# Kernel optimization log

Measured on AMD Instinct MI355X. Metric: run time of the kernel, lower is better.

## Reference

```python
"""Two layers of a chunk-causal hybrid encoder trunk (Griffin-style gated parallel branches).

Each layer: h = RMSNorm(x); one combined input projection of h is split into four branches of
width 512 (4 heads x 128 each):
  A  DSA-style sparse attention: lightweight indexer I[t,s] = sum_h w[t,h] relu(q_idx[t,h].k_idx[s]),
     top-k admissible keys per query (k = min(256, L/4)), gathered, softmax attention with QK-norm, NoPE.
  B  RetNet retention, chunkwise-recurrent form, multi-scale per-head decay, rotary relative phase.
  C  HGRN2 gated linear recurrence with state expansion and a per-layer forget-gate lower bound.
  M  cross-attention (4 heads, QK-norm) into 256 memory tokens.
Each branch output is multiplied by a SiLU gate path of its own width, projected to D_MODEL,
scaled by a per-channel sigmoid gate from h, summed over branches, then one output projection
is added to the residual stream.

Inputs: x (BATCH, SEQ, D_MODEL), mem (BATCH, 256, D_MODEL), per-layer parameters stacked on a
leading DEPTH axis. Output: (BATCH, SEQ, D_MODEL).
"""
import jax
import jax.numpy as jnp
from jax import lax

D_MODEL = 2048
BATCH = 4
SEQ = 4096
DEPTH = 2

CHUNK = 64
N_MEM = 256
N_BRANCH = 4
BRANCH_WIDTH = D_MODEL // 4
HEAD_DIM = 128
N_HEADS = BRANCH_WIDTH // HEAD_DIM
IDX_HEADS = 8
IDX_DIM = 64
TOPK_MAX = 256
Q_BLOCK = 128
ROPE_BASE = 10000.0
EPS = 1e-6
W = BRANCH_WIDTH
SPLIT_SIZES = (W, W, W, W, IDX_HEADS * IDX_DIM, IDX_DIM, IDX_HEADS,
               W, W, W, W,
               W, W, W, W,
               W, W,
               N_BRANCH * D_MODEL)
IN_WIDTH = sum(SPLIT_SIZES)


def rms_norm(x, g):
    xf = x.astype(jnp.float32)
    y = xf * lax.rsqrt(jnp.mean(xf * xf, axis=-1, keepdims=True) + EPS)
    return (y * g.astype(jnp.float32)).astype(x.dtype)


def head_rms_norm(t, g):
    tf = t.astype(jnp.float32)
    y = tf * lax.rsqrt(jnp.mean(tf * tf, axis=-1, keepdims=True) + EPS)
    return (y * g.astype(jnp.float32)).astype(t.dtype)


def split_cols(u):
    parts = []
    off = 0
    for n in SPLIT_SIZES:
        parts.append(u[..., off:off + n])
        off += n
    return parts


def rope_tables(seq):
    inv = ROPE_BASE ** (-jnp.arange(0, HEAD_DIM, 2, dtype=jnp.float32) / HEAD_DIM)
    ang = jnp.arange(seq, dtype=jnp.float32)[:, None] * inv[None, :]
    return jnp.cos(ang), jnp.sin(ang)


def rope(t, cos, sin):
    half = HEAD_DIM // 2
    t1 = t[..., :half].astype(jnp.float32)
    t2 = t[..., half:].astype(jnp.float32)
    c, s = cos[:, None, :], sin[:, None, :]
    return jnp.concatenate([t1 * c - t2 * s, t1 * s + t2 * c], axis=-1).astype(t.dtype)


def sparse_index_attention(q, k, v, qi, ki, wi):
    B, S, H, Dh = q.shape
    n_sel = min(TOPK_MAX, S // 4)
    nb = S // Q_BLOCK
    key_chunk = jnp.arange(S) // CHUNK

    def to_blocks(t):
        return jnp.moveaxis(t.reshape(B, nb, Q_BLOCK, *t.shape[2:]), 1, 0)

    def block(args):
        start, qb, qib, wib = args
        q_chunk = (start + jnp.arange(Q_BLOCK)) // CHUNK
        visible = key_chunk[None, :] <= q_chunk[:, None]
        rel = jax.nn.relu(jnp.einsum('bqhd,bsd->bqhs', qib, ki).astype(jnp.float32) * IDX_DIM ** -0.5)
        score = jnp.einsum('bqh,bqhs->bqs', wib.astype(jnp.float32) * IDX_HEADS ** -0.5, rel)
        score = jnp.where(visible[None], score, -jnp.inf)
        _, sel = lax.top_k(score, n_sel)
        sel_ok = key_chunk[sel] <= q_chunk[None, :, None]
        ks = jax.vmap(lambda kk, ii: kk[ii])(k, sel)
        vs = jax.vmap(lambda vv, ii: vv[ii])(v, sel)
        logits = jnp.einsum('bqhd,bqkhd->bhqk', qb, ks).astype(jnp.float32) * HEAD_DIM ** -0.5
        logits = jnp.where(sel_ok[:, None], logits, -jnp.inf)
        p = jax.nn.softmax(logits, axis=-1).astype(vs.dtype)
        return jnp.einsum('bhqk,bqkhd->bqhd', p, vs)

    starts = jnp.arange(nb) * Q_BLOCK
    out = lax.map(block, (starts, to_blocks(q), to_blocks(qi), to_blocks(wi)))
    return jnp.moveaxis(out, 0, 1).reshape(B, S, H, Dh)


def retention(q, k, v):
    B, S, H, d = q.shape
    nc = S // CHUNK
    q = q.astype(jnp.float32).reshape(B, nc, CHUNK, H, d)
    k = k.astype(jnp.float32).reshape(B, nc, CHUNK, H, d)
    v = v.astype(jnp.float32).reshape(B, nc, CHUNK, H, d)
    log_g = jnp.log1p(-jnp.exp2(-5.0 - jnp.arange(H, dtype=jnp.float32)))
    pos = jnp.arange(CHUNK, dtype=jnp.float32)
    intra = jnp.exp(log_g[:, None, None] * jnp.abs(pos[:, None] - pos[None, :]))
    s = jnp.einsum('bnchd,bnehd->bnhce', q, k) * intra
    o_intra = jnp.einsum('bnhce,bnehd->bnchd', s, v)
    k_dec = k * jnp.exp(log_g[None, :] * (CHUNK - 1 - pos)[:, None])[:, :, None]
    kv = jnp.einsum('bnehd,bnehv->nbhdv', k_dec, v)
    chunk_decay = jnp.exp(log_g * CHUNK)[None, :, None, None]

    def step(state, kv_n):
        return chunk_decay * state + kv_n, state

    _, s_prev = lax.scan(step, jnp.zeros_like(kv[0]), kv)
    q_dec = q * jnp.exp(log_g[None, :] * (pos + 1.0)[:, None])[:, :, None]
    o_inter = jnp.einsum('bnchd,nbhdv->bnchv', q_dec, s_prev)
    return (o_intra + o_inter).reshape(B, S, H, d)


def hgrn2(f, i, q):
    B, S, H, d = q.shape
    nc = S // CHUNK
    f = f.astype(jnp.float32).reshape(B, nc, CHUNK, H, d)
    i = i.astype(jnp.float32).reshape(B, nc, CHUNK, H, d)
    q = q.astype(jnp.float32).reshape(B, nc, CHUNK, H, d)
    kin = 1.0 - f

    def tmaj(t):
        return jnp.moveaxis(t, 2, 0)

    def step(state, inp):
        f_t, k_t, i_t, q_t = inp
        state = f_t[..., None] * state + k_t[..., None] * i_t[..., None, :]
        return state, jnp.einsum('bnhd,bnhdv->bnhv', q_t, state)

    s0 = jnp.zeros((B, nc, H, d, d), jnp.float32)
    s_local, o_intra = lax.scan(step, s0, (tmaj(f), tmaj(kin), tmaj(i), tmaj(q)))
    o_intra = jnp.moveaxis(o_intra, 0, 2)
    cum = jnp.cumsum(jnp.log(f), axis=2)
    chunk_decay = jnp.exp(cum[:, :, -1])

    def cstep(state, inp):
        dec, sl = inp
        return dec[..., None] * state + sl, state

    _, s_prev = lax.scan(cstep, jnp.zeros((B, H, d, d), jnp.float32),
                         (jnp.moveaxis(chunk_decay, 1, 0), jnp.moveaxis(s_local, 1, 0)))
    o_inter = jnp.einsum('bnchd,nbhdv->bnchv', q * jnp.exp(cum), s_prev)
    return (o_intra + o_inter).reshape(B, S, H, d)


def memory_attention(q, mk, mv):
    logits = jnp.einsum('bshd,bmhd->bhsm', q, mk).astype(jnp.float32) * HEAD_DIM ** -0.5
    p = jax.nn.softmax(logits, axis=-1).astype(mv.dtype)
    return jnp.einsum('bhsm,bmhd->bshd', p, mv)


def hybrid_layer(x, mem, norm_g, w_in, qk_g, ret_g, hgrn_g, lb, w_mem_kv, w_branch, w_out, cos, sin):
    B, S, _ = x.shape
    dt = x.dtype
    h = rms_norm(x, norm_g)
    u = h @ w_in
    (a_q, a_k, a_v, a_z, a_qi, a_ki, a_wi,
     b_q, b_k, b_v, b_z,
     c_f, c_i, c_q, c_z,
     m_q, m_z, gates) = split_cols(u)

    def heads(t):
        return t.reshape(t.shape[0], t.shape[1], N_HEADS, HEAD_DIM)

    y_a = sparse_index_attention(head_rms_norm(heads(a_q), qk_g[0]), head_rms_norm(heads(a_k), qk_g[1]),
                                 heads(a_v), a_qi.reshape(B, S, IDX_HEADS, IDX_DIM), a_ki, a_wi)
    y_b = retention(rope(heads(b_q), cos, sin), rope(heads(b_k), cos, sin) * HEAD_DIM ** -0.5, heads(b_v))
    y_b = head_rms_norm(y_b, ret_g)
    f = lb + (1.0 - lb) * jax.nn.sigmoid(heads(c_f).astype(jnp.float32))
    y_c = head_rms_norm(hgrn2(f, heads(c_i), heads(c_q)), hgrn_g)
    mkv = mem @ w_mem_kv
    m_k, m_v = mkv[..., :W], mkv[..., W:]
    y_m = memory_attention(head_rms_norm(heads(m_q), qk_g[2]), head_rms_norm(heads(m_k), qk_g[3]), heads(m_v))

    gate_all = gates.reshape(B, S, N_BRANCH, D_MODEL)
    merged = jnp.zeros_like(x)
    for n, (y, z) in enumerate(((y_a, a_z), (y_b, b_z), (y_c, c_z), (y_m, m_z))):
        branch = y.reshape(B, S, W).astype(dt) * jax.nn.silu(z)
        merged = merged + jax.nn.sigmoid(gate_all[:, :, n]) * (branch @ w_branch[n])
    return x + merged @ w_out


def setup_inputs(seed: int = 0) -> dict:
    key = jax.random.key(seed)
    ks = jax.random.split(key, 12)
    x = jax.random.normal(ks[0], (BATCH, SEQ, D_MODEL), jnp.float32)
    mem = jax.random.normal(ks[1], (BATCH, N_MEM, D_MODEL), jnp.float32)
    norm_g = 1.0 + 0.02 * jax.random.normal(ks[2], (DEPTH, D_MODEL), jnp.float32)
    w_in = jax.random.normal(ks[3], (DEPTH, D_MODEL, IN_WIDTH), jnp.float32) * D_MODEL ** -0.5
    qk_norm_g = 1.0 + 0.02 * jax.random.normal(ks[4], (DEPTH, 4, HEAD_DIM), jnp.float32)
    ret_norm_g = 1.0 + 0.02 * jax.random.normal(ks[5], (DEPTH, N_HEADS, HEAD_DIM), jnp.float32)
    hgrn_norm_g = 1.0 + 0.02 * jax.random.normal(ks[6], (DEPTH, N_HEADS, HEAD_DIM), jnp.float32)
    lb_logits = 0.5 * jax.random.normal(ks[7], (DEPTH, N_HEADS, HEAD_DIM), jnp.float32)
    w_mem_kv = jax.random.normal(ks[8], (DEPTH, D_MODEL, 2 * W), jnp.float32) * D_MODEL ** -0.5
    w_branch = jax.random.normal(ks[9], (DEPTH, N_BRANCH, W, D_MODEL), jnp.float32) * W ** -0.5
    w_out = jax.random.normal(ks[10], (DEPTH, D_MODEL, D_MODEL), jnp.float32) * D_MODEL ** -0.5
    return {'x': x, 'mem': mem, 'norm_g': norm_g, 'w_in': w_in, 'qk_norm_g': qk_norm_g,
            'ret_norm_g': ret_norm_g, 'hgrn_norm_g': hgrn_norm_g, 'lb_logits': lb_logits,
            'w_mem_kv': w_mem_kv, 'w_branch': w_branch, 'w_out': w_out}


def reference(x, mem, norm_g, w_in, qk_norm_g, ret_norm_g, hgrn_norm_g, lb_logits, w_mem_kv, w_branch, w_out):
    seq = x.shape[1]
    p = jax.nn.softmax(lb_logits.astype(jnp.float32), axis=0)
    lower_bounds = jnp.cumsum(p, axis=0) - p[0:1]
    cos, sin = rope_tables(seq)
    for l in range(DEPTH):
        x = hybrid_layer(x, mem, norm_g[l], w_in[l], qk_norm_g[l], ret_norm_g[l], hgrn_norm_g[l],
                         lower_bounds[l], w_mem_kv[l], w_branch[l], w_out[l], cos, sin)
    return x
```

## Files before the change

### kernel.hip

```cpp
#include <hip/hip_runtime.h>
#include <hip/hip_cooperative_groups.h>
#include <cstdio>
namespace cg = cooperative_groups;

#ifndef PHMASK
#define PHMASK 127
#endif
#ifndef P2SEL
#define P2SEL 7
#endif
#ifndef MULTI_LAUNCH
#define MULTI_LAUNCH 0
#endif

#define DI __device__ __forceinline__
#define LAS __attribute__((address_space(3)))
typedef unsigned short bf16_t;
typedef short bf16x8 __attribute__((ext_vector_type(8)));
typedef short s16x4 __attribute__((ext_vector_type(4)));
typedef float f32x4 __attribute__((ext_vector_type(4)));
typedef float f32x16 __attribute__((ext_vector_type(16)));
typedef unsigned u32x4 __attribute__((ext_vector_type(4)));
typedef unsigned u32x2 __attribute__((ext_vector_type(2)));
typedef unsigned long long u64;
// ... 134 lines not shown
            PG8_LDB(B1, 1, 1); PG8_STAGE(PG8_SB(1, 0), b3, voffB);
            PG8_BAR; PG8_WAIT_L(0); PG8_MMA(0, 1, At, B1); PG8_BAR;
            PG8_LDA(At, 1, 1); PG8_STAGE(PG8_SA(1, 0), a3, voffA);
            PG8_BAR; PG8_WAIT_L(0); PG8_MMA(1, 0, At, B0); PG8_BAR; PG8_SCHED;
            PG8_STAGE(PG8_SB(1, 1), b3 + hstepB, voffB);
            PG8_WAIT_V(6); PG8_BAR; PG8_MMA(1, 1, At, B1); PG8_BAR;
            if (Hook::ON) { PG8_SCHED; HK(acc, cur, t, wr, wc, fr, fq); PG8_SCHED; }
        }
        E(acc, cur, wr, wc, fr, fq);
        if (!has_next) break;
#pragma unroll
        for (int a = 0; a < 2; ++a)
#pragma unroll
            for (int b = 0; b < 2; ++b)
#pragma unroll
                for (int m = 0; m < 4; ++m)
#pragma unroll
                    for (int n = 0; n < 2; ++n) acc[a][b][m][n] = (f32x4){0.f, 0.f, 0.f, 0.f};
        cur = nxt; cA = nA; cB = nB; ++ui;
    }
    PG8_WAIT_V(0);
    if (wr == 0) PG8_BAR;
    PG8_BAR;
#undef PG8_SA
#undef PG8_SB
#undef PG8_STAGE
#undef PG8_LDA
#undef PG8_LDB
#undef PG8_MMA
#undef PG8_WAIT_V
#undef PG8_WAIT_L
#undef PG8_BAR
#undef PG8_SCHED
}

struct EpiBf16 {
    static constexpr bool PERM = true;
    bf16_t* O; int ldc; int sig_pn;
    DI void operator()(const f32x4 (&acc)[2][2][4][2], const Unit& u, int wr, int wc, int fr, int fq) const {
        const int row0 = u.pm * BM + wr * 64 + fr, col0 = u.pn * BM + wc * 32 + 8 * fq;
        const bool sg = u.pn >= sig_pn;
#pragma unroll
        for (int ai = 0; ai < 2; ++ai)
#pragma unroll
            for (int m = 0; m < 4; ++m) { bf16_t* rowp = O + (size_t)(row0 + ai * HALF + m * 16) * ldc + col0;
#pragma unroll
                for (int bj = 0; bj < 2; ++bj) { f32x4 v0 = acc[ai][bj][m][0], v1 = acc[ai][bj][m][1];
                    if (sg) {
#pragma unroll
                        for (int j = 0; j < 4; ++j) { v0[j] = sigmoidf_(v0[j]); v1[j] = sigmoidf_(v1[j]); } }
                    u32x4 w; w.x = pk2(v0[0], v0[1]); w.y = pk2(v0[2], v0[3]); w.z = pk2(v1[0], v1[1]); w.w = pk2(v1[2], v1[3]);
                    *(u32x4*)(rowp + bj * HALF) = w; }
                __builtin_amdgcn_sched_barrier(0); }
    }
};
struct EpiGateRatio {
    static constexpr bool PERM = false;
    bf16_t* U;
    DI void operator()(const f32x4 (&acc)[2][2][4][2], const Unit& u, int wr, int wc, int fr, int fq) const {
        const int row0 = u.pm * BM + wr * 64 + fr, c0 = u.pn * 64 + 16 * wc + 4 * fq;
#pragma unroll
        for (int ai = 0; ai < 2; ++ai)
#pragma unroll
            for (int m = 0; m < 4; ++m) { bf16_t* rowp = U + (size_t)(row0 + ai * HALF + m * 16) * LDU + G_OFF + c0;
                float r0[4], r1[4], r2[4], g3[4];
#pragma unroll
                for (int j = 0; j < 4; ++j) { const float e0 = __expf(-acc[ai][0][m][0][j]), e1 = __expf(-acc[ai][0][m][1][j]), e2 = __expf(-acc[ai][1][m][0][j]), e3 = __expf(-acc[ai][1][m][1][j]);
                    const float i0 = __builtin_amdgcn_rcpf(1.0f + e0), i1 = __builtin_amdgcn_rcpf(1.0f + e1), i2 = __builtin_amdgcn_rcpf(1.0f + e2), i3 = __builtin_amdgcn_rcpf(1.0f + e3);
                    r0[j] = (1.0f + e1) * i0; r1[j] = (1.0f + e2) * i1; r2[j] = (1.0f + e3) * i2; g3[j] = i3; }
                u32x2 w;
                w.x = pk2(r0[0], r0[1]); w.y = pk2(r0[2], r0[3]); *(u32x2*)(rowp) = w;
                w.x = pk2(r1[0], r1[1]); w.y = pk2(r1[2], r1[3]); *(u32x2*)(rowp + 2048) = w;
                w.x = pk2(r2[0], r2[1]); w.y = pk2(r2[2], r2[3]); *(u32x2*)(rowp + 4096) = w;
                w.x = pk2(g3[0], g3[1]); w.y = pk2(g3[2], g3[3]); *(u32x2*)(rowp + 6144) = w;
                __builtin_amdgcn_sched_barrier(0); }
    }
};
struct HookGate {
    static constexpr bool ON = true;
    const bf16_t* U;
    DI void operator()(f32x4 (&acc)[2][2][4][2], const Unit& u, int t, int wr, int wc, int fr, int fq) const {
        if ((t & 7) != 6 || t >= 24) return;
        const int seg = t >> 3;
        int row0 = u.pm * BM + wr * 64 + fr, col0 = u.pn * BM + wc * 32 + 4 * fq;
        asm volatile("" : "+v"(row0), "+v"(col0));
#pragma unroll
        for (int ai = 0; ai < 2; ++ai) {
            u32x2 ga[4][4];
#pragma unroll
            for (int m = 0; m < 4; ++m) { const bf16_t* gp = U + (size_t)(row0 + ai * HALF + m * 16) * LDU + G_OFF + seg * 2048 + col0;
#pragma unroll
                for (int bj = 0; bj < 2; ++bj)
#pragma unroll
                    for (int n = 0; n < 2; ++n) ga[m][bj * 2 + n] = *(const u32x2*)(gp + bj * HALF + n * 16); }
#pragma unroll
            for (int m = 0; m < 4; ++m)
#pragma unroll
                for (int bj = 0; bj < 2; ++bj)
#pragma unroll
                    for (int n = 0; n < 2; ++n) { const u32x2 a = ga[m][bj * 2 + n];
                        f32x4& v = acc[ai][bj][m][n];
                        v[0] *= lo16(a.x); v[1] *= hi16(a.x); v[2] *= lo16(a.y); v[3] *= hi16(a.y); }
            __builtin_amdgcn_sched_barrier(0); }
    }
};
struct EpiMerged {
    static constexpr bool PERM = false;
    bf16_t* Mb; const bf16_t* U;
    DI void operator()(const f32x4 (&acc)[2][2][4][2], const Unit& u, int wr, int wc, int fr, int fq) const {
        const int row0 = u.pm * BM + wr * 64 + fr, col0 = u.pn * BM + wc * 32 + 4 * fq;
#pragma unroll
        for (int ai = 0; ai < 2; ++ai) {
            u32x2 gw[4][4];
#pragma unroll
            for (int m = 0; m < 4; ++m) { const size_t row = (size_t)(row0 + ai * HALF + m * 16);
#pragma unroll
                for (int bj = 0; bj < 2; ++bj)
#pragma unroll
                    for (int n = 0; n < 2; ++n) gw[m][bj * 2 + n] = *(const u32x2*)(U + row * LDU + G_OFF + 3 * 2048 + col0 + bj * HALF + n * 16); }
#pragma unroll
            for (int m = 0; m < 4; ++m) { const size_t row = (size_t)(row0 + ai * HALF + m * 16);
#pragma unroll
                for (int bj = 0; bj < 2; ++bj)
#pragma unroll
                    for (int n = 0; n < 2; ++n) { const int col = col0 + bj * HALF + n * 16; const u32x2 g = gw[m][bj * 2 + n];
                        const f32x4 v = acc[ai][bj][m][n];
                        u32x2 w; w.x = pk2(v[0] * lo16(g.x), v[1] * hi16(g.x)); w.y = pk2(v[2] * lo16(g.y), v[3] * hi16(g.y));
                        *(u32x2*)(Mb + row * 2048 + col) = w; } }
            __builtin_amdgcn_sched_barrier(0); }
    }
};
struct EpiOut {
    static constexpr bool PERM = false;
    const float* xin; float* out;
    DI void operator()(const f32x4 (&acc)[2][2][4][2], const Unit& u, int wr, int wc, int fr, int fq) const {
        const int row0 = u.pm * BM + wr * 64 + fr, col0 = u.pn * BM + wc * 32 + 4 * fq;
#pragma unroll
        for (int ai = 0; ai < 2; ++ai) {
            f32x4 xv[4][4];
#pragma unroll
            for (int m = 0; m < 4; ++m) { const size_t row = (size_t)(row0 + ai * HALF + m * 16);
#pragma unroll
                for (int bj = 0; bj < 2; ++bj)
#pragma unroll
                    for (int n = 0; n < 2; ++n) xv[m][bj * 2 + n] = *(const f32x4*)(xin + row * 2048 + col0 + bj * HALF + n * 16); }
#pragma unroll
            for (int m = 0; m < 4; ++m) { const size_t row = (size_t)(row0 + ai * HALF + m * 16);
#pragma unroll
                for (int bj = 0; bj < 2; ++bj)
#pragma unroll
                    for (int n = 0; n < 2; ++n) *(f32x4*)(out + row * 2048 + col0 + bj * HALF + n * 16) = xv[m][bj * 2 + n] + acc[ai][bj][m][n]; }
            __builtin_amdgcn_sched_barrier(0); }
    }
};
}

DI void tr_tile(const int tid, bf16_t* sT, const float* __restrict__ src, int ld_src, int k0, int n0, bf16_t* __restrict__ dst, int ld_dst, int koff, bool winmap) {
    const int n4 = (tid & 31) * 4, kb = tid >> 5;
    const int n = n0 + n4; int sc = n;
    if (winmap) {
        if (n < G_OFF) sc = (n < 2632) ? n : (n < 2816 ? -1 : n - 184);
        else {
            const int t = n - G_OFF, tc = t & 255, bj = tc >> 7, wc = (tc >> 5) & 3, n1 = (tc >> 4) & 1, fq = (tc >> 2) & 3;
            sc = (G_OFF - 184) + (2 * bj + n1) * 2048 + 64 * (t >> 8) + 16 * wc + 4 * fq; }
    }
    f32x4 v[4];
#pragma unroll
    for (int i = 0; i < 4; ++i) v[i] = (sc >= 0) ? *(const f32x4*)(src + (size_t)(k0 + i * 16 + kb) * ld_src + sc) : (f32x4){0.f, 0.f, 0.f, 0.f};
#pragma unroll
    for (int i = 0; i < 4; ++i)
#pragma unroll
        for (int e = 0; e < 4; ++e) sT[(n4 + e) * 66 + i * 16 + kb] = f2bf(v[i][e]);
    __syncthreads();
#pragma unroll
    for (int h = 0; h < 2; ++h) { const int n2 = (tid >> 3) + h * 64, kc = (tid & 7) * 8; const unsigned* sp = (const unsigned*)(sT + n2 * 66 + kc);
        u32x4 w; w.x = sp[0]; w.y = sp[1]; w.z = sp[2]; w.w = sp[3];
        *(u32x4*)(dst + (size_t)(n0 + n2) * ld_dst + koff + k0 + kc) = w; }
    __syncthreads();
}

DI void phase_prep(const int tid, const int bid, unsigned char* smem, const Params& p, int l) {
    bf16_t* sT = (bf16_t*)smem;
    const int G = gridDim.x, wid = tid >> 6, lane = tid & 63;
    bf16_t* WinT = (bf16_t*)(p.ws + OFF_WINT); bf16_t* WbrT = (bf16_t*)(p.ws + OFF_WBRT); bf16_t* WoutT = (bf16_t*)(p.ws + OFF_WOUT); bf16_t* WmkvT = (bf16_t*)(p.ws + OFF_WMKV);
    for (int t = bid; t < 4032 + 512 + 512 + 256; t += G) {
        if (t < 4032) { const int kt = t & 31, ntl = t >> 5; tr_tile(tid, sT, p.w_in + (size_t)l * 2048 * IN_W, IN_W, kt * 64, ntl * 128, WinT, 2048, 0, true); }
        else if (t < 4544) { const int u = t - 4032, nb = u >> 7, rem = u & 127, kt = rem & 7, ct = rem >> 3;
            tr_tile(tid, sT, p.w_branch + ((size_t)(l * 4 + nb) * 512) * 2048, 2048, kt * 64, ct * 128, WbrT, 2048, nb * 512, false); }
        else if (t < 5056) { const int u = t - 4544, kt = u & 31, ntl = u >> 5; tr_tile(tid, sT, p.w_out + (size_t)l * 2048 * 2048, 2048, kt * 64, ntl * 128, WoutT, 2048, 0, false); }
        else { const int u = t - 5056, kt = u & 31, ntl = u >> 5; tr_tile(tid, sT, p.w_mem_kv + (size_t)l * 2048 * 1024, 1024, kt * 64, ntl * 128, WmkvT, 2048, 0, false); }
    }
    const float* xin = l == 0 ? p.x : p.out; const float* g = p.norm_g + l * 2048; bf16_t* H = (bf16_t*)(p.ws + OFF_H);
    for (int row = bid * 8 + wid; row < T_; row += G * 8) {
        const float* xr = xin + (size_t)row * 2048; f32x4 v[8]; float ss = 0.f;
#pragma unroll
        for (int i = 0; i < 8; ++i) { v[i] = *(const f32x4*)(xr + i * 256 + lane * 4); ss += v[i][0] * v[i][0] + v[i][1] * v[i][1] + v[i][2] * v[i][2] + v[i][3] * v[i][3]; }
#pragma unroll
        for (int m = 32; m >= 1; m >>= 1) ss += __shfl_xor(ss, m);
        const float rs = rsqrtf(ss * (1.f / 2048.f) + 1e-6f);
#pragma unroll
        for (int i = 0; i < 8; ++i) { const f32x4 gg = *(const f32x4*)(g + i * 256 + lane * 4); u32x2 w; w.x = pk2(v[i][0] * rs * gg[0], v[i][1] * rs * gg[1]); w.y = pk2(v[i][2] * rs * gg[2], v[i][3] * rs * gg[3]);
            *(u32x2*)(H + (size_t)row * 2048 + i * 256 + lane * 4) = w; }
    }
    if (l == 0) {
        bf16_t* memb = (bf16_t*)(p.ws + OFF_MEMB);
        for (int i = bid * 512 + tid; i < 1024 * 2048 / 4; i += G * 512) { const f32x4 v = *(const f32x4*)(p.mem + (size_t)i * 4); u32x2 w; w.x = pk2(v[0], v[1]); w.y = pk2(v[2], v[3]); *(u32x2*)(memb + (size_t)i * 4) = w; }
        float* rope = (float*)(p.ws + OFF_ROPE);
        for (int i = bid * 512 + tid; i < 4096 * 64; i += G * 512) { const int pos = i >> 6, fi = i & 63;
            const float inv = __builtin_amdgcn_exp2f(-(float)fi * (13.287712379549449f / 64.f));
            const float ang = (float)pos * inv;
            const double rev = (double)ang * 0.15915494309189535; const float fr = (float)(rev - floor(rev));
// ... 158 lines not shown
    bf16_t* sK = (bf16_t*)(smem + AT_SK); bf16_t* sV = (bf16_t*)(smem + AT_SV);
    const bf16_t* U = (const bf16_t*)(p.ws + OFF_U); const bf16_t* MKV = (const bf16_t*)(p.ws + OFF_MKV);
    const u64* mask = (const u64*)(p.ws + OFF_MASK);
    const int wid = tid >> 6, lane = tid & 63, l31 = lane & 31, hh = lane >> 5;
    const size_t row = (size_t)b * S_ + q0 + wid * 32 + l31;
    bf16x8 qf[8];
    { const bf16_t* qp = U + row * LDU + (MODE == 0 ? M_Q : A_Q) + hd * 128 + 8 * hh;
#pragma unroll
      for (int s = 0; s < 8; ++s) qf[s] = *(const bf16x8*)(qp + 16 * s); }
    ot[0] = zero16(); ot[1] = zero16(); ot[2] = zero16(); ot[3] = zero16(); lsum = 0.f;
    const int skey = tid >> 4, spart = tid & 15;
    const bf16_t* kbase = MODE == 0 ? MKV + (size_t)(b * 256 + skey) * 1024 + hd * 128 + spart * 8 : U + ((size_t)b * S_ + skey) * LDU + A_K + hd * 128 + spart * 8;
    const size_t ldk = MODE == 0 ? 1024 : LDU, voff = MODE == 0 ? 512 : (A_V - A_K);
    u32x4 kr[2], vr[2]; u64 mwc = 0ull, mwn = 0ull;
    const int i16 = lane & 15, tq = i16 >> 2, tp = i16 & 3, tgrp = l31 >> 4;
    __syncthreads();
    { const bf16_t* kp = kbase + (size_t)kt0 * 64 * ldk;
      kr[0] = *(const u32x4*)kp; kr[1] = *(const u32x4*)(kp + 32 * ldk); vr[0] = *(const u32x4*)(kp + voff); vr[1] = *(const u32x4*)(kp + 32 * ldk + voff);
      if (MODE == 1) mwc = mask[row * 64 + kt0];
      *(u32x4*)(sK + skey * 136 + spart * 8) = kr[0]; *(u32x4*)(sK + (skey + 32) * 136 + spart * 8) = kr[1];
      *(u32x4*)(sV + skey * 160 + spart * 8) = vr[0]; *(u32x4*)(sV + (skey + 32) * 160 + spart * 8) = vr[1]; }
    if (kt0 + 1 < kt1) { const bf16_t* kp = kbase + (size_t)(kt0 + 1) * 64 * ldk;
        kr[0] = *(const u32x4*)kp; kr[1] = *(const u32x4*)(kp + 32 * ldk); vr[0] = *(const u32x4*)(kp + voff); vr[1] = *(const u32x4*)(kp + 32 * ldk + voff);
        if (MODE == 1) mwn = mask[row * 64 + kt0 + 1]; }
    __syncthreads();
    int cur = 0;
    for (int kt = kt0; kt < kt1; ++kt) {
        const bf16_t* sKc = sK + cur * AT_BUF; const bf16_t* sVc = sV + cur * AT_BUF;
        const u64 mwh = mwc >> (4 * hh);
        if (kt + 1 < kt1) { bf16_t* sKn = sK + (cur ^ 1) * AT_BUF; bf16_t* sVn = sV + (cur ^ 1) * AT_BUF;
            *(u32x4*)(sKn + skey * 136 + spart * 8) = kr[0]; *(u32x4*)(sKn + (skey + 32) * 136 + spart * 8) = kr[1];
            *(u32x4*)(sVn + skey * 160 + spart * 8) = vr[0]; *(u32x4*)(sVn + (skey + 32) * 160 + spart * 8) = vr[1];
            mwc = mwn; }
        if (kt + 2 < kt1) { const bf16_t* kp = kbase + (size_t)(kt + 2) * 64 * ldk;
            kr[0] = *(const u32x4*)kp; kr[1] = *(const u32x4*)(kp + 32 * ldk); vr[0] = *(const u32x4*)(kp + voff); vr[1] = *(const u32x4*)(kp + 32 * ldk + voff);
            if (MODE == 1) mwn = mask[row * 64 + kt + 2]; }
        f32x16 st[2]; st[0] = zero16(); st[1] = zero16();
#pragma unroll
        for (int mt = 0; mt < 2; ++mt)
#pragma unroll
            for (int s = 0; s < 8; ++s) { const bf16x8 kf = *(const bf16x8*)(sKc + (32 * mt + l31) * 136 + 16 * s + 8 * hh); st[mt] = MFMA32(kf, qf[s], st[mt]); }
        bf16x8 pb[2][2];
#pragma unroll
        for (int mt = 0; mt < 2; ++mt) {
            const int mw32 = (int)(unsigned)(mwh >> (32 * mt));
#pragma unroll
            for (int r = 0; r < 16; ++r) { float pv = __builtin_amdgcn_exp2f(st[mt][r] * (0.08838834764831845f * 1.4426950408889634f));
                if (MODE == 1) pv = __int_as_float(__float_as_int(pv) & __builtin_amdgcn_sbfe(mw32, (r & 3) + 8 * (r >> 2), 1));
                lsum += pv; st[mt][r] = pv; }
            pb[mt][0] = pack8(st[mt][0], st[mt][1], st[mt][2], st[mt][3], st[mt][4], st[mt][5], st[mt][6], st[mt][7]);
            pb[mt][1] = pack8(st[mt][8], st[mt][9], st[mt][10], st[mt][11], st[mt][12], st[mt][13], st[mt][14], st[mt][15]);
        }
#pragma unroll
        for (int i = 0; i < 4; ++i)
#pragma unroll
            for (int mt = 0; mt < 2; ++mt)
#pragma unroll
                for (int s2 = 0; s2 < 2; ++s2) { const bf16_t* vp = sVc + (32 * mt + 16 * s2 + 4 * hh + tq) * 160 + 32 * i + 16 * tgrp + 4 * tp;
                    const s16x4 lo = __builtin_amdgcn_ds_read_tr16_b64_v4i16((LAS s16x4*)vp), hi = __builtin_amdgcn_ds_read_tr16_b64_v4i16((LAS s16x4*)(vp + 8 * 160));
                    ot[i] = MFMA32(__builtin_shufflevector(lo, hi, 0, 1, 2, 3, 4, 5, 6, 7), pb[mt][s2], ot[i]); }
        __syncthreads();
        cur ^= 1;
    }
    lsum += __shfl_xor(lsum, 32);
}

DI void attnM_item(const int tid, unsigned char* smem, const Params& p, int item) {
    const bf16_t* U = (const bf16_t*)(p.ws + OFF_U); bf16_t* Y = (bf16_t*)(p.ws + OFF_Y);
    const int wid = tid >> 6, lane = tid & 63, l31 = lane & 31, hh = lane >> 5;
    const int b = item >> 6, qt = (item >> 2) & 15, hd = item & 3, q0 = qt * 256;
    f32x16 ot[4]; float lsum;
    attn_range<0>(tid, smem, p, b, hd, q0, 0, 4, ot, lsum);
    const size_t row = (size_t)b * S_ + q0 + wid * 32 + l31; const float inv = 1.0f / lsum;
#pragma unroll
    for (int i = 0; i < 4; ++i)
#pragma unroll
        for (int rg = 0; rg < 4; ++rg) { const int col = hd * 128 + 32 * i + 8 * rg + 4 * hh;
            const u32x2 zw = *(const u32x2*)(U + row * LDU + M_Z + col);
            u32x2 w; w.x = pk2(ot[i][4 * rg] * inv * siluf_(lo16(zw.x)), ot[i][4 * rg + 1] * inv * siluf_(hi16(zw.x)));
            w.y = pk2(ot[i][4 * rg + 2] * inv * siluf_(lo16(zw.y)), ot[i][4 * rg + 3] * inv * siluf_(hi16(zw.y)));
            *(u32x2*)(Y + row * 2048 + 3 * 512 + col) = w; }
}
DI void attnA_item(const int tid, unsigned char* smem, const Params& p, int item) {
    bf16_t* Opart = (bf16_t*)(p.ws + OFF_R1); float* lpart = (float*)(p.ws + OFF_R1) + (size_t)2 * T_ * 512;
    const int wid = tid >> 6, lane = tid & 63, l31 = lane & 31, hh = lane >> 5;
    const int b = item >> 6, hd = (item >> 4) & 3, pr = (item >> 1) & 7, half = item & 1;
#pragma unroll 1
    for (int sub = 0; sub < 2; ++sub) {
        const int qt = sub == 0 ? pr : 15 - pr, n2 = 2 * (qt + 1), q0 = qt * 256;
        f32x16 ot[4]; float lsum;
        attn_range<1>(tid, smem, p, b, hd, q0, half * n2, (half + 1) * n2, ot, lsum);
        const size_t row = (size_t)b * S_ + q0 + wid * 32 + l31;
        bf16_t* op = Opart + ((size_t)half * T_ + row) * 512 + hd * 128;
#pragma unroll
        for (int i = 0; i < 4; ++i)
#pragma unroll
            for (int rg = 0; rg < 4; ++rg) { u32x2 w; w.x = pk2(ot[i][4 * rg], ot[i][4 * rg + 1]); w.y = pk2(ot[i][4 * rg + 2], ot[i][4 * rg + 3]);
                *(u32x2*)(op + 32 * i + 8 * rg + 4 * hh) = w; }
        if (hh == 0) lpart[((size_t)half * T_ + row) * 4 + hd] = lsum;
    }
}
DI void attnA_finalize(const int tid, const int bid, const Params& p) {
    const bf16_t* Opart = (const bf16_t*)(p.ws + OFF_R1); const float* lpart = (const float*)(p.ws + OFF_R1) + (size_t)2 * T_ * 512;
    const bf16_t* U = (const bf16_t*)(p.ws + OFF_U); bf16_t* Y = (bf16_t*)(p.ws + OFF_Y);
    for (int i = bid * 512 + tid; i < T_ * 128; i += gridDim.x * 512) { const int row = i >> 7, c4 = (i & 127) * 4, hd = c4 >> 7;
        const u32x2 w0 = *(const u32x2*)(Opart + (size_t)row * 512 + c4), w1 = *(const u32x2*)(Opart + ((size_t)T_ + row) * 512 + c4);
        const f32x4 o0 = {lo16(w0.x), hi16(w0.x), lo16(w0.y), hi16(w0.y)}, o1 = {lo16(w1.x), hi16(w1.x), lo16(w1.y), hi16(w1.y)};
        const float inv = 1.0f / (lpart[(size_t)row * 4 + hd] + lpart[((size_t)T_ + row) * 4 + hd]);
        const u32x2 zw = *(const u32x2*)(U + (size_t)row * LDU + A_Z + c4);
        u32x2 w; w.x = pk2((o0[0] + o1[0]) * inv * siluf_(lo16(zw.x)), (o0[1] + o1[1]) * inv * siluf_(hi16(zw.x)));
        w.y = pk2((o0[2] + o1[2]) * inv * siluf_(lo16(zw.y)), (o0[3] + o1[3]) * inv * siluf_(hi16(zw.y)));
        *(u32x2*)(Y + (size_t)row * 2048 + c4) = w; }
}

constexpr int CK_SQ = 0, CK_SK = 17408, CK_SQD = 34816, CK_SVT = 52224, CK_SKDT = 70656, CK_CUM = 89088, CK_TOT = 122112, CK_RED = 124160;
DI float lgamma_h(int hd) { return hd == 0 ? -0.031748698314580301f : hd == 1 ? -0.015748356968139168f : hd == 2 ? -0.0078431774610258928f : -0.0039138993211363287f; }

template <int PH>
DI void chunk_item(const int tid, unsigned char* smem, const Params& p, int l, int item) {
    bf16_t* sQ = (bf16_t*)(smem + CK_SQ); bf16_t* sK = (bf16_t*)(smem + CK_SK); bf16_t* sQd = (bf16_t*)(smem + CK_SQD);
    bf16_t* sVt = (bf16_t*)(smem + CK_SVT); bf16_t* sKdT = (bf16_t*)(smem + CK_SKDT);
    float* sCum = (float*)(smem + CK_CUM); float* sTot = (float*)(smem + CK_TOT); float* sRed = (float*)(smem + CK_RED);
    const bf16_t* U = (const bf16_t*)(p.ws + OFF_U); bf16_t* Y = (bf16_t*)(p.ws + OFF_Y);
    const int wid = tid >> 6, lane = tid & 63, l31 = lane & 31, hh = lane >> 5;
    const int mode = item >> 10, rem = item & 1023, b = rem >> 8, hd = (rem >> 6) & 3, n = rem & 63;
    bf16_t* ST = (bf16_t*)(p.ws + (mode == 0 ? OFF_STB : OFF_STC)) + (size_t)rem * 16384;
    const float lg = lgamma_h(hd);
    __syncthreads();
    {
        const int s = tid & 63, wd = tid >> 6; const size_t row = (size_t)b * S_ + n * 64 + s;
        const bf16_t* ur = U + row * LDU;
        if (mode == 0) {
            const int pos = n * 64 + s; const float* rope = (const float*)(p.ws + OFF_ROPE);
            float cs[8], sn[8];
            { const f32x4 c0 = *(const f32x4*)(rope + pos * 64 + wd * 8), c1 = *(const f32x4*)(rope + pos * 64 + wd * 8 + 4);
              const f32x4 s0 = *(const f32x4*)(rope + 4096 * 64 + pos * 64 + wd * 8), s1 = *(const f32x4*)(rope + 4096 * 64 + pos * 64 + wd * 8 + 4);
#pragma unroll
              for (int e = 0; e < 4; ++e) { cs[e] = c0[e]; cs[4 + e] = c1[e]; sn[e] = s0[e]; sn[4 + e] = s1[e]; } }
            float k1[8], k2[8], ka[8], kb[8];
            unpack8(*(const u32x4*)(ur + B_K + hd * 128 + wd * 8), k1); unpack8(*(const u32x4*)(ur + B_K + hd * 128 + 64 + wd * 8), k2);
#pragma unroll
            for (int e = 0; e < 8; ++e) { ka[e] = (k1[e] * cs[e] - k2[e] * sn[e]) * 0.08838834764831845f; kb[e] = (k1[e] * sn[e] + k2[e] * cs[e]) * 0.08838834764831845f; }
            if (PH == 4) {
                float q1[8], q2[8], qa[8], qb[8];
                unpack8(*(const u32x4*)(ur + B_Q + hd * 128 + wd * 8), q1); unpack8(*(const u32x4*)(ur + B_Q + hd * 128 + 64 + wd * 8), q2);
#pragma unroll
                for (int e = 0; e < 8; ++e) { qa[e] = q1[e] * cs[e] - q2[e] * sn[e]; qb[e] = q1[e] * sn[e] + q2[e] * cs[e]; }
                *(bf16x8*)(sQ + s * 136 + wd * 8) = pack8(qa[0], qa[1], qa[2], qa[3], qa[4], qa[5], qa[6], qa[7]);
                *(bf16x8*)(sQ + s * 136 + 64 + wd * 8) = pack8(qb[0], qb[1], qb[2], qb[3], qb[4], qb[5], qb[6], qb[7]);
                const float gqd = __expf(lg * (float)(s + 1));
                *(bf16x8*)(sQd + s * 136 + wd * 8) = pack8(qa[0] * gqd, qa[1] * gqd, qa[2] * gqd, qa[3] * gqd, qa[4] * gqd, qa[5] * gqd, qa[6] * gqd, qa[7] * gqd);
                *(bf16x8*)(sQd + s * 136 + 64 + wd * 8) = pack8(qb[0] * gqd, qb[1] * gqd, qb[2] * gqd, qb[3] * gqd, qb[4] * gqd, qb[5] * gqd, qb[6] * gqd, qb[7] * gqd);
                *(bf16x8*)(sK + s * 136 + wd * 8) = pack8(ka[0], ka[1], ka[2], ka[3], ka[4], ka[5], ka[6], ka[7]);
                *(bf16x8*)(sK + s * 136 + 64 + wd * 8) = pack8(kb[0], kb[1], kb[2], kb[3], kb[4], kb[5], kb[6], kb[7]);
            } else {
                const float gkd = __expf(lg * (float)(63 - s));
#pragma unroll
                for (int e = 0; e < 8; ++e) { sKdT[(wd * 8 + e) * 72 + s] = f2bf(ka[e] * gkd); sKdT[(64 + wd * 8 + e) * 72 + s] = f2bf(kb[e] * gkd); }
            }
            const u32x4 v0 = *(const u32x4*)(ur + B_V + hd * 128 + wd * 16), v1 = *(const u32x4*)(ur + B_V + hd * 128 + wd * 16 + 8);
            const unsigned w[8] = {v0.x, v0.y, v0.z, v0.w, v1.x, v1.y, v1.z, v1.w};
#pragma unroll
            for (int e = 0; e < 8; ++e) { sVt[(wd * 16 + 2 * e) * 72 + s] = (bf16_t)(w[e] & 0xffffu); sVt[(wd * 16 + 2 * e + 1) * 72 + s] = (bf16_t)(w[e] >> 16); }
        } else {
            const int d0 = wd * 16;
            float cf[16], kfv[16];
            unpack8(*(const u32x4*)(ur + C_F + hd * 128 + d0), cf); unpack8(*(const u32x4*)(ur + C_F + hd * 128 + d0 + 8), cf + 8);
#pragma unroll
            for (int e = 0; e < 16; ++e) {
                float lb = 0.f;
                if (l == 1) lb = sigmoidf_(p.lb_logits[512 + hd * 128 + d0 + e] - p.lb_logits[hd * 128 + d0 + e]);
                const float sg = sigmoidf_(cf[e]); const float f = lb + (1.f - lb) * sg;
                kfv[e] = (1.f - lb) * (1.f - sg);
                sCum[s * 129 + d0 + e] = fmaxf(__logf(f), -30.f);
            }
            __syncthreads();
            { const int seg = tid >> 7, d = tid & 127; float run = 0.f;
#pragma unroll
              for (int i = 0; i < 16; ++i) { const int ix = (seg * 16 + i) * 129 + d; run += sCum[ix]; sCum[ix] = run; }
              sTot[seg * 128 + d] = run; }
            __syncthreads();
            { const int seg = tid >> 7, d = tid & 127; float off = 0.f;
              for (int g = 0; g < seg; ++g) off += sTot[g * 128 + d];
              if (seg > 0) {
#pragma unroll
                  for (int i = 0; i < 16; ++i) sCum[(seg * 16 + i) * 129 + d] += off; } }
            __syncthreads();
            if (PH == 4) {
                float q[16];
                unpack8(*(const u32x4*)(ur + C_Q + hd * 128 + d0), q); unpack8(*(const u32x4*)(ur + C_Q + hd * 128 + d0 + 8), q + 8);
// ... 285 lines not shown
```

Measured before the change: 3.941 ms.

## Widen gate loads via permuted epilogue layout; keep attention partials in fp32

The merged-GEMM gate hook and epilogue switch to a permuted accumulator column layout (PERM=true, 8*fq column offset), so each lane loads and stores 16-byte vectors instead of pairs of 8-byte ones. Separately, the split-KV sparse attention partial outputs are now written and read as fp32 rather than bf16, which doubles the scratch traffic for those partials but avoids rounding before the cross-half merge. The PERM change depends on the GEMM core honouring the flag consistently with the new offsets.

```diff
diff --git a/kernel.hip b/kernel.hip
--- a/kernel.hip
+++ b/kernel.hip
@@ -240,51 +240,44 @@
     DI void operator()(f32x4 (&acc)[2][2][4][2], const Unit& u, int t, int wr, int wc, int fr, int fq) const {
         if ((t & 7) != 6 || t >= 24) return;
         const int seg = t >> 3;
-        int row0 = u.pm * BM + wr * 64 + fr, col0 = u.pn * BM + wc * 32 + 4 * fq;
+        int row0 = u.pm * BM + wr * 64 + fr, col0 = u.pn * BM + wc * 32 + 8 * fq;
         asm volatile("" : "+v"(row0), "+v"(col0));
 #pragma unroll
         for (int ai = 0; ai < 2; ++ai) {
-            u32x2 ga[4][4];
+            u32x4 ga[4][2];
 #pragma unroll
             for (int m = 0; m < 4; ++m) { const bf16_t* gp = U + (size_t)(row0 + ai * HALF + m * 16) * LDU + G_OFF + seg * 2048 + col0;
 #pragma unroll
-                for (int bj = 0; bj < 2; ++bj)
-#pragma unroll
-                    for (int n = 0; n < 2; ++n) ga[m][bj * 2 + n] = *(const u32x2*)(gp + bj * HALF + n * 16); }
+                for (int bj = 0; bj < 2; ++bj) ga[m][bj] = *(const u32x4*)(gp + bj * HALF); }
 #pragma unroll
             for (int m = 0; m < 4; ++m)
 #pragma unroll
-                for (int bj = 0; bj < 2; ++bj)
-#pragma unroll
-                    for (int n = 0; n < 2; ++n) { const u32x2 a = ga[m][bj * 2 + n];
-                        f32x4& v = acc[ai][bj][m][n];
-                        v[0] *= lo16(a.x); v[1] *= hi16(a.x); v[2] *= lo16(a.y); v[3] *= hi16(a.y); }
+                for (int bj = 0; bj < 2; ++bj) { const u32x4 a = ga[m][bj];
+                    f32x4& v0 = acc[ai][bj][m][0]; f32x4& v1 = acc[ai][bj][m][1];
+                    v0[0] *= lo16(a.x); v0[1] *= hi16(a.x); v0[2] *= lo16(a.y); v0[3] *= hi16(a.y);
+                    v1[0] *= lo16(a.z); v1[1] *= hi16(a.z); v1[2] *= lo16(a.w); v1[3] *= hi16(a.w); }
             __builtin_amdgcn_sched_barrier(0); }
     }
 };
 struct EpiMerged {
-    static constexpr bool PERM = false;
+    static constexpr bool PERM = true;
     bf16_t* Mb; const bf16_t* U;
     DI void operator()(const f32x4 (&acc)[2][2][4][2], const Unit& u, int wr, int wc, int fr, int fq) const {
-        const int row0 = u.pm * BM + wr * 64 + fr, col0 = u.pn * BM + wc * 32 + 4 * fq;
+        const int row0 = u.pm * BM + wr * 64 + fr, col0 = u.pn * BM + wc * 32 + 8 * fq;
 #pragma unroll
         for (int ai = 0; ai < 2; ++ai) {
-            u32x2 gw[4][4];
+            u32x4 gw[4][2];
 #pragma unroll
             for (int m = 0; m < 4; ++m) { const size_t row = (size_t)(row0 + ai * HALF + m * 16);
 #pragma unroll
-                for (int bj = 0; bj < 2; ++bj)
-#pragma unroll
-                    for (int n = 0; n < 2; ++n) gw[m][bj * 2 + n] = *(const u32x2*)(U + row * LDU + G_OFF + 3 * 2048 + col0 + bj * HALF + n * 16); }
+                for (int bj = 0; bj < 2; ++bj) gw[m][bj] = *(const u32x4*)(U + row * LDU + G_OFF + 3 * 2048 + col0 + bj * HALF); }
 #pragma unroll
             for (int m = 0; m < 4; ++m) { const size_t row = (size_t)(row0 + ai * HALF + m * 16);
 #pragma unroll
-                for (int bj = 0; bj < 2; ++bj)
-#pragma unroll
-                    for (int n = 0; n < 2; ++n) { const int col = col0 + bj * HALF + n * 16; const u32x2 g = gw[m][bj * 2 + n];
-                        const f32x4 v = acc[ai][bj][m][n];
-                        u32x2 w; w.x = pk2(v[0] * lo16(g.x), v[1] * hi16(g.x)); w.y = pk2(v[2] * lo16(g.y), v[3] * hi16(g.y));
-                        *(u32x2*)(Mb + row * 2048 + col) = w; } }
+                for (int bj = 0; bj < 2; ++bj) { const u32x4 g = gw[m][bj]; const f32x4 v0 = acc[ai][bj][m][0], v1 = acc[ai][bj][m][1];
+                    u32x4 w; w.x = pk2(v0[0] * lo16(g.x), v0[1] * hi16(g.x)); w.y = pk2(v0[2] * lo16(g.y), v0[3] * hi16(g.y));
+                    w.z = pk2(v1[0] * lo16(g.z), v1[1] * hi16(g.z)); w.w = pk2(v1[2] * lo16(g.w), v1[3] * hi16(g.w));
+                    *(u32x4*)(Mb + row * 2048 + col0 + bj * HALF) = w; } }
             __builtin_amdgcn_sched_barrier(0); }
     }
 };
@@ -609,7 +602,7 @@
             *(u32x2*)(Y + row * 2048 + 3 * 512 + col) = w; }
 }
 DI void attnA_item(const int tid, unsigned char* smem, const Params& p, int item) {
-    bf16_t* Opart = (bf16_t*)(p.ws + OFF_R1); float* lpart = (float*)(p.ws + OFF_R1) + (size_t)2 * T_ * 512;
+    float* Opart = (float*)(p.ws + OFF_R1); float* lpart = Opart + (size_t)2 * T_ * 512;
     const int wid = tid >> 6, lane = tid & 63, l31 = lane & 31, hh = lane >> 5;
     const int b = item >> 6, hd = (item >> 4) & 3, pr = (item >> 1) & 7, half = item & 1;
 #pragma unroll 1
@@ -618,21 +611,20 @@
         f32x16 ot[4]; float lsum;
         attn_range<1>(tid, smem, p, b, hd, q0, half * n2, (half + 1) * n2, ot, lsum);
         const size_t row = (size_t)b * S_ + q0 + wid * 32 + l31;
-        bf16_t* op = Opart + ((size_t)half * T_ + row) * 512 + hd * 128;
+        float* op = Opart + ((size_t)half * T_ + row) * 512 + hd * 128;
 #pragma unroll
         for (int i = 0; i < 4; ++i)
 #pragma unroll
-            for (int rg = 0; rg < 4; ++rg) { u32x2 w; w.x = pk2(ot[i][4 * rg], ot[i][4 * rg + 1]); w.y = pk2(ot[i][4 * rg + 2], ot[i][4 * rg + 3]);
-                *(u32x2*)(op + 32 * i + 8 * rg + 4 * hh) = w; }
+            for (int rg = 0; rg < 4; ++rg) { f32x4 v; v[0] = ot[i][4 * rg]; v[1] = ot[i][4 * rg + 1]; v[2] = ot[i][4 * rg + 2]; v[3] = ot[i][4 * rg + 3];
+                *(f32x4*)(op + 32 * i + 8 * rg + 4 * hh) = v; }
         if (hh == 0) lpart[((size_t)half * T_ + row) * 4 + hd] = lsum;
     }
 }
 DI void attnA_finalize(const int tid, const int bid, const Params& p) {
-    const bf16_t* Opart = (const bf16_t*)(p.ws + OFF_R1); const float* lpart = (const float*)(p.ws + OFF_R1) + (size_t)2 * T_ * 512;
+    const float* Opart = (const float*)(p.ws + OFF_R1); const float* lpart = Opart + (size_t)2 * T_ * 512;
     const bf16_t* U = (const bf16_t*)(p.ws + OFF_U); bf16_t* Y = (bf16_t*)(p.ws + OFF_Y);
     for (int i = bid * 512 + tid; i < T_ * 128; i += gridDim.x * 512) { const int row = i >> 7, c4 = (i & 127) * 4, hd = c4 >> 7;
-        const u32x2 w0 = *(const u32x2*)(Opart + (size_t)row * 512 + c4), w1 = *(const u32x2*)(Opart + ((size_t)T_ + row) * 512 + c4);
-        const f32x4 o0 = {lo16(w0.x), hi16(w0.x), lo16(w0.y), hi16(w0.y)}, o1 = {lo16(w1.x), hi16(w1.x), lo16(w1.y), hi16(w1.y)};
+        const f32x4 o0 = *(const f32x4*)(Opart + (size_t)row * 512 + c4), o1 = *(const f32x4*)(Opart + ((size_t)T_ + row) * 512 + c4);
         const float inv = 1.0f / (lpart[(size_t)row * 4 + hd] + lpart[((size_t)T_ + row) * 4 + hd]);
         const u32x2 zw = *(const u32x2*)(U + (size_t)row * LDU + A_Z + c4);
         u32x2 w; w.x = pk2((o0[0] + o1[0]) * inv * siluf_(lo16(zw.x)), (o0[1] + o1[1]) * inv * siluf_(hi16(zw.x)));
```

Measured after the change: 3.873 ms, median of 2. No clear change (-1.7%).
